# Performance work log

Hardware: AMD Instinct MI355X
Metric: run time of the kernel (lower is better)

Reference implementation:

```python
"""Hybrid decoder block: parallel head groups (Hymba-style) of forgetting attention (FoX)
and RG-LRU (Griffin/Hawk), each branch SiLU-gated (Mamba-block style, no separate MLP),
sandwich RMSNorm (Gemma-2), and gated per-layer input embeddings (Gemma-3n).

Inputs:
  x : (BATCH, SEQ, D_MODEL) float32 residual stream
  p : (DEPTH, BATCH, SEQ, 256) float32 per-layer input embeddings
  weights: see setup_inputs()
Output:
  (BATCH, SEQ, D_MODEL) float32
"""
import jax, jax.numpy as jnp
from jax import lax

D_MODEL = 1024
BATCH = 8
SEQ = 4096
DEPTH = 1

HEAD_DIM = 128
N_ATTN_HEADS = D_MODEL // HEAD_DIM
D_ATTN = N_ATTN_HEADS * HEAD_DIM
D_LRU = D_MODEL
N_LRU_BLOCKS = 8
LRU_BLOCK = D_LRU // N_LRU_BLOCKS
CONV_WIDTH = 4
LRU_C = 8.0
D_MIX = D_ATTN + D_LRU
D_PLE = 256
Q_BLOCK = 128
RMS_EPS = 1e-6
D_IN = 4 * D_ATTN + N_ATTN_HEADS + 2 * D_LRU
SPLIT_POINTS = [D_ATTN, 2 * D_ATTN, 3 * D_ATTN, 3 * D_ATTN + N_ATTN_HEADS,
                4 * D_ATTN + N_ATTN_HEADS, 4 * D_ATTN + N_ATTN_HEADS + D_LRU]


def rmsnorm(x, g):
    xf = x.astype(jnp.float32)
    y = xf * lax.rsqrt(jnp.mean(xf * xf, axis=-1, keepdims=True) + RMS_EPS) * g.astype(jnp.float32)
    return y.astype(x.dtype)


def forgetting_attention(q, k, v, f_logit):
    """q, k, v: (B, S, H, Dh); f_logit: (B, S, H). Causal softmax attention with
    logit[t, s] += c[t] - c[s], c = cumsum(log sigmoid(f_logit)). Returns (B, S, H*Dh)."""
    B, S, H, Dh = q.shape
    nblk = S // Q_BLOCK
    scale = HEAD_DIM ** -0.5
    q = q.transpose(0, 2, 1, 3)
    k = k.transpose(0, 2, 1, 3)
    v = v.transpose(0, 2, 1, 3)
    c = jnp.cumsum(jax.nn.log_sigmoid(f_logit.astype(jnp.float32)), axis=1).transpose(0, 2, 1)
    qb = q.reshape(B, H, nblk, Q_BLOCK, Dh).transpose(2, 0, 1, 3, 4)
    cb = c.reshape(B, H, nblk, Q_BLOCK).transpose(2, 0, 1, 3)
    kpos = jnp.arange(S)

    def one_block(args):
        qi, ci, bi = args
        qpos = bi * Q_BLOCK + jnp.arange(Q_BLOCK)
        s = jnp.einsum('bhqd,bhkd->bhqk', qi, k, preferred_element_type=jnp.float32) * scale
        s = s + (ci[:, :, :, None] - c[:, :, None, :])
        s = jnp.where(kpos[None, :] <= qpos[:, None], s, -jnp.inf)
        w = jax.nn.softmax(s, axis=-1)
        return jnp.einsum('bhqk,bhkd->bhqd', w.astype(v.dtype), v)

    ob = lax.map(one_block, (qb, cb, jnp.arange(nblk)))
    return ob.transpose(1, 0, 3, 2, 4).reshape(B, S, H * Dh)


def causal_depthwise_conv(x, w, b):
    """x: (B, S, C); w: (CONV_WIDTH, C); b: (C,). y_t = sum_j w[j] x_{t-3+j} + b."""
    y = lax.conv_general_dilated(
        x, w[:, None, :].astype(x.dtype), window_strides=(1,),
        padding=[(CONV_WIDTH - 1, 0)], dimension_numbers=('NWC', 'WIO', 'NWC'),
        feature_group_count=x.shape[-1])
    return y + b


def rg_lru(xc, w_r, b_r, w_i, b_i, lam):
    """Real-gated linear recurrent unit over positions. xc: (B, S, D_LRU)."""
    B, S, _ = xc.shape
    xb = xc.reshape(B, S, N_LRU_BLOCKS, LRU_BLOCK)
    r = jax.nn.sigmoid((jnp.einsum('bsnj,njk->bsnk', xb, w_r).reshape(B, S, D_LRU) + b_r).astype(jnp.float32))
    i = jax.nn.sigmoid((jnp.einsum('bsnj,njk->bsnk', xb, w_i).reshape(B, S, D_LRU) + b_i).astype(jnp.float32))
    log_a = -LRU_C * r * jax.nn.softplus(-lam.astype(jnp.float32))
    a = jnp.exp(log_a)
    u = jnp.sqrt(-jnp.expm1(2.0 * log_a)) * (i * xc.astype(jnp.float32))

    def combine(left, right):
        a_l, b_l = left
        a_r, b_r2 = right
        return a_l * a_r, a_r * b_l + b_r2

    _, h = lax.associative_scan(combine, (a, u), axis=1)
    return h.astype(xc.dtype)


def setup_inputs(seed: int = 0) -> dict:
    key = jax.random.key(seed)
    ks = jax.random.split(key, 24)
    f32 = jnp.float32
    nrm = lambda k, shape, s: jax.random.normal(k, shape, f32) * s
    x = jax.random.normal(ks[0], (BATCH, SEQ, D_MODEL), f32)
    p = jax.random.normal(ks[1], (DEPTH, BATCH, SEQ, D_PLE), f32)
    w_in = nrm(ks[2], (DEPTH, D_MODEL, D_IN), D_MODEL ** -0.5)
    b_f = jnp.linspace(1.0, 6.0, N_ATTN_HEADS, dtype=f32)[None, :] + nrm(ks[3], (DEPTH, N_ATTN_HEADS), 0.1)
    pre_gain = 1.0 + nrm(ks[4], (DEPTH, D_MODEL), 0.05)
    post_gain = 1.0 + nrm(ks[5], (DEPTH, D_MODEL), 0.05)
    conv_w = nrm(ks[6], (DEPTH, CONV_WIDTH, D_LRU), CONV_WIDTH ** -0.5)
    conv_b = nrm(ks[7], (DEPTH, D_LRU), 0.01)
    w_rgate = nrm(ks[8], (DEPTH, N_LRU_BLOCKS, LRU_BLOCK, LRU_BLOCK), LRU_BLOCK ** -0.5)
    b_rgate = nrm(ks[9], (DEPTH, D_LRU), 0.01)
    w_igate = nrm(ks[10], (DEPTH, N_LRU_BLOCKS, LRU_BLOCK, LRU_BLOCK), LRU_BLOCK ** -0.5)
    b_igate = nrm(ks[11], (DEPTH, D_LRU), 0.01)
    a_pow = jax.random.uniform(ks[12], (DEPTH, D_LRU), f32, minval=0.9, maxval=0.999)
    a0 = a_pow ** (1.0 / LRU_C)
    lru_lambda = jnp.log(a0) - jnp.log1p(-a0)
    attn_out_gain = 1.0 + nrm(ks[13], (DEPTH, D_ATTN), 0.05)
    lru_out_gain = 1.0 + nrm(ks[14], (DEPTH, D_LRU), 0.05)
    w_out = nrm(ks[15], (DEPTH, D_MIX, D_MODEL), D_MIX ** -0.5)
    w_ple = nrm(ks[16], (DEPTH, D_PLE, D_MODEL), D_PLE ** -0.5)
    ple_gain = 1.0 + nrm(ks[17], (DEPTH, D_MODEL), 0.05)
    w_ple_gate = nrm(ks[18], (DEPTH, D_MODEL, D_MODEL), D_MODEL ** -0.5)
    b_ple_gate = nrm(ks[19], (DEPTH, D_MODEL), 0.01)
    return {"x": x, "p": p, "w_in": w_in, "b_f": b_f, "pre_gain": pre_gain,
            "post_gain": post_gain, "conv_w": conv_w, "conv_b": conv_b,
            "w_rgate": w_rgate, "b_rgate": b_rgate, "w_igate": w_igate, "b_igate": b_igate,
            "lru_lambda": lru_lambda, "attn_out_gain": attn_out_gain, "lru_out_gain": lru_out_gain,
            "w_out": w_out, "w_ple": w_ple, "ple_gain": ple_gain,
            "w_ple_gate": w_ple_gate, "b_ple_gate": b_ple_gate}


def reference(x, p, w_in, b_f, pre_gain, post_gain, conv_w, conv_b, w_rgate, b_rgate,
              w_igate, b_igate, lru_lambda, attn_out_gain, lru_out_gain, w_out,
              w_ple, ple_gain, w_ple_gate, b_ple_gate):
    B, S, _ = x.shape
    h = x
    for i in range(DEPTH):
        xn = rmsnorm(h, pre_gain[i])
        z = xn @ w_in[i]
        q, k, v, fl, g_attn, x_lru, g_lru = jnp.split(z, SPLIT_POINTS, axis=-1)
        fl = fl + b_f[i]
        o_attn = forgetting_attention(q.reshape(B, S, N_ATTN_HEADS, HEAD_DIM),
                                      k.reshape(B, S, N_ATTN_HEADS, HEAD_DIM),
                                      v.reshape(B, S, N_ATTN_HEADS, HEAD_DIM), fl)
        y_attn = rmsnorm(o_attn, attn_out_gain[i]) * jax.nn.silu(g_attn)
        xc = causal_depthwise_conv(x_lru, conv_w[i], conv_b[i])
        o_lru = rg_lru(xc, w_rgate[i], b_rgate[i], w_igate[i], b_igate[i], lru_lambda[i])
        y_lru = rmsnorm(o_lru, lru_out_gain[i]) * jax.nn.silu(g_lru)
        mix = jnp.concatenate([y_attn, y_lru], axis=-1) @ w_out[i]
        h = h + rmsnorm(mix, post_gain[i])
        e = rmsnorm(p[i] @ w_ple[i], ple_gain[i])
        gate = jax.nn.sigmoid(h @ w_ple_gate[i] + b_ple_gate[i])
        h = h + gate * e
    return h
```

## Files before the change

### kernel.hip

```cpp
#include <hip/hip_runtime.h>
#include <hip/hip_bf16.h>
#include <hip/hip_cooperative_groups.h>
#include <cstdio>
#include <cstdint>
namespace cg = cooperative_groups;

#ifndef N_LAUNCHES
#define N_LAUNCHES 1
#endif

namespace pg8 {
#define PG8_LAS __attribute__((address_space(3)))
typedef unsigned short bf16_t;
typedef short bf16x8 __attribute__((ext_vector_type(8)));
typedef float f32x4 __attribute__((ext_vector_type(4)));
typedef unsigned u32x4 __attribute__((ext_vector_type(4)));
constexpr int BM = 256, BK = 64, HALF = 128, HTB = HALF * BK * 2  , STAGE_BYTES = 8 * HTB, NXCD = 8, WGM = 8;

__host__ __device__ __forceinline__ int lds_byte(int r, int c) { const int st = (r >> 4) * 2 + (c >> 5), rr = r & 15, cc = c & 31, ob = rr * 64 + cc * 2; return st * 1024 + (ob ^ (((ob >> 9) & 1) << 5)); }
__host__ __device__ __forceinline__ void stage_rc(int b, int& R, int& C) { const int st = b / 1024, sb = b % 1024, swz = sb ^ (((sb >> 9) & 1) << 5); R = (st >> 1) * 16 + swz / 64; C = (st & 1) * 32 + (swz % 64) / 2; }
__host__ __device__ __forceinline__ int perm32(int rho) { const int n = rho >> 4, i = rho & 15; return 8 * (i >> 2) + 4 * n + (i & 3); }

struct Unit { int pm, pn, ui; };
struct Gemm { const bf16_t* A; const bf16_t* A2; const bf16_t* Bt; int M, N, K, lda, nt0; };
// ... 608 lines not shown
    nloc = mine > 0u ? mine : 1u; nx = cnt > 0u ? cnt : 1u;
}

__device__ __forceinline__ void xcd_barrier(const XcdBarrier& b) {
    asm volatile("s_waitcnt vmcnt(0)" ::: "memory");
    __syncthreads();
    if (threadIdx.x == 0) {
        unsigned* bar = b.bar;
        __builtin_amdgcn_s_waitcnt(0);
        unsigned nloc = b.st[0], nx = b.st[1];
        if (nloc == 0u) { xcd_barrier_complete(bar, b.x, nloc, nx); b.st[0] = nloc; b.st[1] = nx; }
        const unsigned old = xb_add(&bar[XB_XSUB(b.x)], 1u);
        const unsigned gen = old / nloc;
        if (old + 1u == (gen + 1u) * nloc) {
            __builtin_amdgcn_fence(__ATOMIC_RELEASE, "agent");
            asm volatile("s_waitcnt vmcnt(0)" ::: "memory");
            const unsigned og = xb_add(&bar[XB_TOP], 1u);
            const unsigned tg = og / nx;
            if (og + 1u == (tg + 1u) * nx) xb_add(&bar[XB_TOPGEN], 1u);
            else XB_SPIN(xb_ld(&bar[XB_TOPGEN]) == tg, bar);
            __builtin_amdgcn_fence(__ATOMIC_ACQUIRE, "agent");
            xb_add(&bar[XB_XGEN(b.x)], 1u);
            asm volatile("s_waitcnt vmcnt(0)" ::: "memory");
        } else {
            XB_SPIN(xb_ld(&bar[XB_XGEN(b.x)]) == gen, bar);
            __builtin_amdgcn_fence(__ATOMIC_ACQUIRE, "agent");
            asm volatile("s_waitcnt vmcnt(0)" ::: "memory");
        }
    }
    __syncthreads();
}

constexpr int M = 32768, DM = 1024, SEQ = 4096, NB = 8, NH = 8, DIN = 6152, N1 = 6144, DPLE = 256;
constexpr size_t MiB = 1u << 20;
constexpr size_t WS_SSQ = 0;
constexpr size_t WS_PSA = 488 * MiB;
constexpr size_t WS_PSL = 489 * MiB;
constexpr size_t WS_PSM = 493 * MiB;
constexpr size_t WS_PSE = 495 * MiB;
constexpr size_t WS_RSX = 512 * 1024;
constexpr size_t WS_BAR = 640 * 1024, BAR_BYTES = 16384;
constexpr size_t WS_LS = 1 * MiB;
constexpr size_t WS_C = 2 * MiB;
constexpr size_t WS_WRT = 3 * MiB, WS_WIT = 3 * MiB + 256 * 1024, WS_WPLE = 3 * MiB + 512 * 1024;
constexpr size_t WS_W1 = 4 * MiB, WS_WOUT = 16 * MiB, WS_WG = 20 * MiB, WS_PB = 24 * MiB, WS_XN = 40 * MiB;
constexpr size_t WS_Q = 104 * MiB, WS_K = 168 * MiB, WS_V = 232 * MiB, WS_YA = 296 * MiB, WS_XL = 360 * MiB, WS_YL = 424 * MiB, WS_END = 497 * MiB;
constexpr size_t WS_EP = WS_Q, WS_MIX = WS_K;
constexpr int LDS_BYTES = 163840;

struct Params { const float* in[20]; float* out; unsigned char* ws; int lo, hi; };

__device__ __forceinline__ float wave_sum(float v) {
#pragma unroll
    for (int o = 1; o < 64; o <<= 1) v += __shfl_xor(v, o);
    return v;
}
__device__ __forceinline__ unsigned pk2(float lo, float hi) { return pg8::cvt_pk_bf16(lo, hi); }
typedef _Float16 h16x8 __attribute__((ext_vector_type(8)));
__device__ __forceinline__ unsigned pkh2(float lo, float hi) { return pg8::cvt_pk_f16(lo, hi); }

__device__ __forceinline__ void tr_item(const float* W, int ldw, int nblk, bf16u* WT, int Kt, int koff, int row_off, const float* ksc, bool recip, LAS float* scr, int item, int lane, bool f16out = false) {
    const int kb = item / nblk, nb = item % nblk, k0 = 64 * kb, n0 = 32 * nb;
    float wv[32];
#pragma unroll
    for (int i = 0; i < 32; ++i) wv[i] = W[(size_t)(k0 + 2 * i + (lane >> 5)) * ldw + n0 + (lane & 31)];
    if (ksc) { float sv[32];
#pragma unroll
        for (int i = 0; i < 32; ++i) sv[i] = ksc[k0 + 2 * i + (lane >> 5)];
#pragma unroll
        for (int i = 0; i < 32; ++i) wv[i] *= recip ? 1.0f / sv[i] : sv[i]; }
#pragma unroll
    for (int i = 0; i < 32; ++i) scr[(2 * i + (lane >> 5)) * 33 + (lane & 31)] = wv[i];
    LDS_WAIT(); asm volatile("" ::: "memory");
    const int c = lane & 7;
#pragma unroll
    for (int j = 0; j < 4; ++j) { const int n = (lane >> 3) + 8 * j; const LAS float* s = scr + (8 * c) * 33 + n;
        v4u o; if (f16out) { o.x = pkh2(s[0 * 33], s[1 * 33]); o.y = pkh2(s[2 * 33], s[3 * 33]); o.z = pkh2(s[4 * 33], s[5 * 33]); o.w = pkh2(s[6 * 33], s[7 * 33]); }
        else { o.x = pk2(s[0 * 33], s[1 * 33]); o.y = pk2(s[2 * 33], s[3 * 33]); o.z = pk2(s[4 * 33], s[5 * 33]); o.w = pk2(s[6 * 33], s[7 * 33]); }
        *(v4u*)(WT + (size_t)(row_off + n0 + n) * Kt + koff + k0 + 8 * c) = o; }
    LDS_WAIT(); asm volatile("" ::: "memory");
}

__device__ __forceinline__ void p0_phase(const Params& P, unsigned char* lds) {
    int tid_l = threadIdx.x; asm volatile("" : "+v"(tid_l));
    const int tid = tid_l, lane = tid & 63, wid = __builtin_amdgcn_readfirstlane(tid >> 6), G = gridDim.x;
    unsigned char* ws = P.ws;
    LAS float* scr = (LAS float*)((LAS unsigned char*)lds + wid * 8448);
    LAS float* wfl = (LAS float*)((LAS unsigned char*)lds + 67584);
    const float* w_in = P.in[2];
    { float wt[16];
#pragma unroll
      for (int j = 0; j < 16; ++j) { const int i = tid + 512 * j; wt[j] = w_in[(size_t)(i >> 3) * DIN + 3072 + (i & 7)]; }
#pragma unroll
      for (int j = 0; j < 16; ++j) { const int i = tid + 512 * j; wfl[(i & 7) * 1024 + (i >> 3)] = wt[j]; } }
    const int gid = blockIdx.x * 512 + tid, NT = G * 512;
    const int gw = blockIdx.x * 8 + wid, NGW = G * 8;
    bf16u* W1t = (bf16u*)(ws + WS_W1); bf16u* Wot = (bf16u*)(ws + WS_WOUT); bf16u* Wgt = (bf16u*)(ws + WS_WG); bf16u* Wpt = (bf16u*)(ws + WS_WPLE);
    bf16u* WrT = (bf16u*)(ws + WS_WRT); bf16u* WiT = (bf16u*)(ws + WS_WIT);
    for (int it = gw; it < 5376; it += NGW) {
        int r = it; const float* W; int ldw, nblk, Kt, koff = 0, row_off = 0, item; bf16u* WT; const float* ksc = nullptr; bool recip = false, f16o = false;
        if (r < 3072) { const int hf = r >= 1536; item = r - hf * 1536; W = w_in + hf * 3080; ldw = DIN; nblk = 96; WT = W1t; Kt = 1024; row_off = hf * 3072; }
        else if ((r -= 3072) < 1024) { const int hf = r >= 512; item = r - hf * 512; W = P.in[15] + (size_t)hf * 1024 * 1024; ldw = 1024; nblk = 32; WT = Wot; Kt = 2048; koff = hf * 1024; ksc = hf ? P.in[14] : P.in[13]; }
        else if ((r -= 1024) < 1024) { const int hf = r >= 512; item = r - hf * 512; W = P.in[18]; ldw = 1024; nblk = 32; WT = Wgt; Kt = 2048; koff = hf * 1024; ksc = hf ? P.in[5] : P.in[4]; recip = !hf; }
        else if ((r -= 1024) < 128) { item = r; W = P.in[16]; ldw = 1024; nblk = 32; WT = Wpt; Kt = 256; }
        else { r -= 128; const int gi = r >= 64; r -= gi * 64; item = r & 7; W = (gi ? P.in[10] : P.in[8]) + (r >> 3) * 16384; ldw = 128; nblk = 4; WT = gi ? WiT : WrT; Kt = 128; row_off = (r >> 3) * 128; f16o = true; }
        tr_item(W, ldw, nblk, WT, Kt, koff, row_off, ksc, recip, scr, item, lane, f16o);
    }
    { const f32x4* p4 = (const f32x4*)P.in[1]; v4u* o = (v4u*)(ws + WS_PB);
      for (int i = gid; i < M * DPLE / 8; i += 4 * NT) { f32x4 a[4], b[4];
#pragma unroll
          for (int k = 0; k < 4; ++k) { const int ii = i + k * NT; const int jj = ii < M * DPLE / 8 ? ii : i; a[k] = p4[2 * jj]; b[k] = p4[2 * jj + 1]; }
#pragma unroll
          for (int k = 0; k < 4; ++k) { const int ii = i + k * NT; if (ii < M * DPLE / 8) { v4u w; w.x = pk2(a[k][0], a[k][1]); w.y = pk2(a[k][2], a[k][3]); w.z = pk2(b[k][0], b[k][1]); w.w = pk2(b[k][2], b[k][3]); o[ii] = w; } } } }
    __syncthreads();
    const float* x = P.in[0]; bf16u* XN = (bf16u*)(ws + WS_XN); float* RSX = (float*)(ws + WS_RSX); float* LS = (float*)(ws + WS_LS);
    f32x4 pg[4];
#pragma unroll
    for (int j = 0; j < 4; ++j) pg[j] = *((const f32x4*)P.in[4] + lane + 64 * j);
    const float bfl = lane < 8 ? P.in[3][lane] : 0.f;
    for (int m0 = gw; m0 < M; m0 += 4 * NGW) {
        f32x4 vr[4][4];
#pragma unroll
        for (int rr = 0; rr < 4; ++rr) { const int mm = m0 + rr * NGW; const f32x4* xa = (const f32x4*)(x + (size_t)(mm < M ? mm : m0) * DM) + lane;
#pragma unroll
            for (int j = 0; j < 4; ++j) vr[rr][j] = xa[64 * j]; }
#pragma unroll
        for (int rr = 0; rr < 4; ++rr) {
            const int m = m0 + rr * NGW; if (m >= M) break;
            f32x4 v[4]; float ss = 0.f;
#pragma unroll
            for (int j = 0; j < 4; ++j) { v[j] = vr[rr][j]; ss += (v[j][0] * v[j][0] + v[j][1] * v[j][1]) + (v[j][2] * v[j][2] + v[j][3] * v[j][3]); }
            ss = wave_sum(ss);
            const float var = ss * (1.0f / DM) + 1e-6f, rstd = 1.0f / sqrtf(var);
            v2u* o8 = (v2u*)(XN + (size_t)m * DM) + lane;
#pragma unroll
            for (int j = 0; j < 4; ++j) { v[j] = v[j] * rstd * pg[j]; v2u w; w.x = pk2(v[j][0], v[j][1]); w.y = pk2(v[j][2], v[j][3]); o8[64 * j] = w; }
            float f[8];
#pragma unroll
            for (int h = 0; h < 8; ++h) { float a = 0.f;
#pragma unroll
                for (int j = 0; j < 4; ++j) { const f32x4 w = *(const LAS f32x4*)(wfl + h * 1024 + 256 * j + 4 * lane); a += (v[j][0] * w[0] + v[j][1] * w[1]) + (v[j][2] * w[2] + v[j][3] * w[3]); }
                f[h] = wave_sum(a); }
            float z = f[0];
#pragma unroll
            for (int h = 1; h < 8; ++h) z = (lane == h) ? f[h] : z;
            z += bfl;
            const float ls = fminf(z, 0.f) - log1pf(__expf(-fabsf(z)));
            if (lane < 8) LS[(size_t)(((m >> 12) * 8 + lane)) * SEQ + (m & 4095)] = ls;
            if (lane == 8) RSX[m] = sqrtf(var);
        }
    }
}

__device__ __forceinline__ void cumsum_phase(const Params& P) {
    int tid_l = threadIdx.x; asm volatile("" : "+v"(tid_l));
    const int tid = tid_l, lane = tid & 63, wid = tid >> 6;
    if (wid != 0) return;
    const float* LS = (const float*)(P.ws + WS_LS); float* C = (float*)(P.ws + WS_C);
    for (int bh = blockIdx.x; bh < 64; bh += gridDim.x) {
        const f32x4* src = (const f32x4*)(LS + (size_t)bh * SEQ + lane * 64); f32x4 v[16]; double tot = 0.0;
#pragma unroll
        for (int i = 0; i < 16; ++i) { v[i] = src[i]; tot += ((double)v[i][0] + (double)v[i][1]) + ((double)v[i][2] + (double)v[i][3]); }
        double inc = tot;
#pragma unroll
        for (int o = 1; o < 64; o <<= 1) { const double t = __shfl_up(inc, o); if (lane >= o) inc += t; }
        double run = inc - tot; constexpr double NRS = -11.313708498984761;
        f32x4* dst = (f32x4*)(C + (size_t)bh * SEQ + lane * 64);
#pragma unroll
        for (int i = 0; i < 16; ++i) { f32x4 o; run += (double)v[i][0]; o[0] = (float)(run * NRS); run += (double)v[i][1]; o[1] = (float)(run * NRS); run += (double)v[i][2]; o[2] = (float)(run * NRS); run += (double)v[i][3]; o[3] = (float)(run * NRS); dst[i] = o; }
    }
}

#define XSWZ(row, colB) ((row) * 256 + ((colB) ^ (((row) & 7) << 4)))
__device__ __forceinline__ int crow16(int r, int hi) { return (r & 3) + 8 * (r >> 2) + 4 * hi; }
__device__ __forceinline__ void lru_phase(const Params& P, unsigned char* lds_g, const bool dry) {
    int tid_l = threadIdx.x; asm volatile("" : "+v"(tid_l));
    const int tid = tid_l, lane = tid & 63, wid = __builtin_amdgcn_readfirstlane(tid >> 6), r32 = lane & 31, hi = lane >> 5;
    LAS unsigned char* lds = (LAS unsigned char*)lds_g;
    LAS unsigned char* XC = lds;
    LAS float* AS = (LAS float*)(lds + 65536);
    LAS float* US = (LAS float*)(lds + 98304);
    LAS float* SEG = (LAS float*)(lds + 131072); LAS float* CW = SEG + 2048; LAS unsigned char* WRS = lds + 141824; LAS unsigned char* WIS = lds + 150016;
    const bf16u* XL = (const bf16u*)(P.ws + WS_XL); bf16u* YL = (bf16u*)(P.ws + WS_YL); float* psl = (float*)(P.ws + WS_PSL);
    const bf16u* WrT = (const bf16u*)(P.ws + WS_WRT); const bf16u* WiT = (const bf16u*)(P.ws + WS_WIT);
    const int cgp = tid & 15, run = tid >> 4;
    const int ch = tid & 31, seg = tid >> 5;
    const int otok = tid >> 1, ohalf = tid & 1;
    for (int item = blockIdx.x; item < 256; item += gridDim.x) {
        const int jq = (item >> 3) & 3, grp = (item & 7) | ((item >> 5) << 3), b = grp >> 3, n = grp & 7;
        __syncthreads();
        for (int i = tid; i < 640; i += 512) CW[i] = i < 512 ? P.in[6][(i >> 7) * 1024 + n * 128 + (i & 127)] : P.in[7][n * 128 + (i - 512)];
        { const int wrow = tid >> 4, wch = tid & 15; const size_t o = (size_t)(n * 128 + jq * 32 + wrow) * 128 + wch * 8;
          *(LAS v4u*)(WRS + XSWZ(wrow, wch * 16)) = *(const v4u*)(WrT + o); *(LAS v4u*)(WIS + XSWZ(wrow, wch * 16)) = *(const v4u*)(WiT + o); }
        const int co = n * 128 + jq * 32 + ch;
        constexpr float L2E = 1.4426950408889634f;
        const float sp8 = 8.0f * log1pf(__expf(-P.in[12][co])), cbr = -P.in[9][co] * L2E, cbi = -P.in[11][co] * L2E, k1 = -sp8 * L2E, k2 = -2.0f * sp8;
        float carry = 0.f;
        const char* xlb = (const char*)(XL + (size_t)(b * SEQ) * DM + n * 128);
        char* ylb = (char*)(YL + (size_t)(b * SEQ) * DM + n * 128 + jq * 32);
        const unsigned xoff = (unsigned)((run * 8) * DM + cgp * 8) * 2u, yoff = (unsigned)(otok * DM + ohalf * 16) * 2u;
        v4u rows[11];
#pragma unroll
        for (int i = 0; i < 11; ++i) { const int s = run * 8 - 3 + i; const unsigned o = (unsigned)((s < 0 ? 0 : s) * DM + cgp * 8) * 2u; v4u v = *(const v4u*)(xlb + o); if (s < 0) v = (v4u){0u, 0u, 0u, 0u}; rows[i] = v; }
        __syncthreads();
        h16x8 w8[4], bb8;
#pragma unroll
        for (int j = 0; j < 4; ++j) { const f32x4 a = *(const LAS f32x4*)(CW + j * 128 + cgp * 8), c = *(const LAS f32x4*)(CW + j * 128 + cgp * 8 + 4);
            w8[j] = (h16x8){(_Float16)a[0], (_Float16)a[1], (_Float16)a[2], (_Float16)a[3], (_Float16)c[0], (_Float16)c[1], (_Float16)c[2], (_Float16)c[3]}; }
        { const f32x4 a = *(const LAS f32x4*)(CW + 512 + cgp * 8), c = *(const LAS f32x4*)(CW + 512 + cgp * 8 + 4);
            bb8 = (h16x8){(_Float16)a[0], (_Float16)a[1], (_Float16)a[2], (_Float16)a[3], (_Float16)c[0], (_Float16)c[1], (_Float16)c[2], (_Float16)c[3]}; }
#pragma unroll 1
        for (int chunk = 0; chunk < 16; ++chunk) {
            const int t0 = chunk * 256;
            LAS float* SEGA = SEG + (chunk & 1) * 1024; LAS float* SEGB = SEGA + 512;
            int tz = tid; asm volatile("" : "+v"(tz));
            const int lane = tz & 63, r32 = lane & 31, hi = lane >> 5, cgp = tz & 15, run = tz >> 4, ch = tz & 31, seg = tz >> 5, otok = tz >> 1, ohalf = tz & 1;
            const unsigned xoff = (unsigned)((run * 8) * DM + cgp * 8) * 2u, yoff = (unsigned)(otok * DM + ohalf * 16) * 2u;
#ifdef NO_PREF
            if (chunk > 0) {
#pragma unroll
                for (int i = 0; i < 11; ++i) rows[i] = *(const v4u*)(xlb + (xoff + (unsigned)((t0 + i - 3) * DM * 2)));
            }
#endif
            {
#pragma unroll
              for (int hf = 0; hf < 2; ++hf) { h16x8 y8[4];
#pragma unroll
                  for (int tk = 0; tk < 4; ++tk) y8[tk] = bb8;
#pragma unroll
                  for (int i = 0; i < 7; ++i) { const h16x8 x8 = __builtin_bit_cast(h16x8, rows[hf * 4 + i]);
#pragma unroll
                      for (int tk = 0; tk < 4; ++tk) { const int j = i - tk; if (j >= 0 && j < 4) y8[tk] = w8[j] * x8 + y8[tk]; } }
#pragma unroll
                  for (int tk = 0; tk < 4; ++tk) *(LAS v4u*)(XC + XSWZ(run * 8 + hf * 4 + tk, cgp * 16)) = __builtin_bit_cast(v4u, y8[tk]); } }
#ifndef NO_PREF
            if (chunk + 1 < 16) {
#pragma unroll
                for (int i = 0; i < 11; ++i) rows[i] = *(const v4u*)(xlb + (xoff + (unsigned)((t0 + 256 + i - 3) * DM * 2)));
            }
#endif
            LDS_WAIT();
            f32x16 R = {}, I = {};
#pragma unroll
            for (int kk = 0; kk < 8; ++kk) { const h16x8 a = *(const LAS h16x8*)(XC + XSWZ(wid * 32 + r32, (kk * 16 + hi * 8) * 2));
                const h16x8 wr_ = *(const LAS h16x8*)(WRS + XSWZ(r32, (kk * 16 + hi * 8) * 2)), wi_ = *(const LAS h16x8*)(WIS + XSWZ(r32, (kk * 16 + hi * 8) * 2));
                R = __builtin_amdgcn_mfma_f32_32x32x16_f16(a, wr_, R, 0, 0, 0); I = __builtin_amdgcn_mfma_f32_32x32x16_f16(a, wi_, I, 0, 0, 0); }
            const unsigned yo = yoff + (unsigned)(t0 * DM * 2);
            const v4u g0 = *(const v4u*)(ylb + yo), g1 = *(const v4u*)(ylb + yo + 16);
            { typedef float f32x2 __attribute__((ext_vector_type(2)));
              const int colB = (jq * 32 + r32) * 2; const f32x2 one2 = (f32x2){1.0f, 1.0f};
#pragma unroll
              for (int r = 0; r < 16; r += 2) { const int tok = wid * 32 + crow16(r, hi);
                const f32x2 rr = (f32x2){R[r], R[r + 1]}, ii = (f32x2){I[r], I[r + 1]};
                const unsigned short xb0 = *(const LAS unsigned short*)(XC + XSWZ(tok, colB & ~15) + (colB & 15)), xb1 = *(const LAS unsigned short*)(XC + XSWZ(tok + 1, colB & ~15) + (colB & 15));
                const f32x2 xcv = (f32x2){(float)__builtin_bit_cast(_Float16, xb0), (float)__builtin_bit_cast(_Float16, xb1)};
                f32x2 t1 = rr * (-L2E) + cbr, t2 = ii * (-L2E) + cbi;
                t1.x = fminf(t1.x, 60.f); t1.y = fminf(t1.y, 60.f); t2.x = fminf(t2.x, 60.f); t2.y = fminf(t2.y, 60.f);
                const f32x2 e1 = (f32x2){__builtin_amdgcn_exp2f(t1.x), __builtin_amdgcn_exp2f(t1.y)}, e2 = (f32x2){__builtin_amdgcn_exp2f(t2.x), __builtin_amdgcn_exp2f(t2.y)};
                const f32x2 d1 = e1 + one2, d2 = e2 + one2, dd = d1 * d2;
                const f32x2 rinv = (f32x2){__builtin_amdgcn_rcpf(dd.x), __builtin_amdgcn_rcpf(dd.y)}, rg = rinv * d2, ig = rinv * d1;
                const f32x2 la2 = rg * k1, x = rg * k2;
                const f32x2 a = (f32x2){__builtin_amdgcn_exp2f(la2.x), __builtin_amdgcn_exp2f(la2.y)};
                f32x2 pz = x * (1.0f / 720.0f) + (1.0f / 120.0f); pz = pz * x + (1.0f / 24.0f); pz = pz * x + (1.0f / 6.0f); pz = pz * x + 0.5f; pz = pz * x + one2;
                const f32x2 ms = -(x * pz), mb = one2 - a * a;
                const f32x2 m2 = (f32x2){x.x > -0.25f ? ms.x : mb.x, x.y > -0.25f ? ms.y : mb.y};
                const f32x2 u = (f32x2){__builtin_amdgcn_sqrtf(m2.x), __builtin_amdgcn_sqrtf(m2.y)} * ig * xcv;
                AS[tok * 32 + r32] = a.x; US[tok * 32 + r32] = u.x; AS[(tok + 1) * 32 + r32] = a.y; US[(tok + 1) * 32 + r32] = u.y; } }
            LDS_WAIT();
            float av[16], uv[16];
#pragma unroll
            for (int i = 0; i < 16; ++i) { av[i] = AS[(seg * 16 + i) * 32 + ch]; uv[i] = US[(seg * 16 + i) * 32 + ch]; }
            { float A = 1.f, h = 0.f;
#pragma unroll
              for (int i = 0; i < 16; ++i) { h = av[i] * h + uv[i]; A *= av[i]; }
              SEGA[seg * 32 + ch] = A; SEGB[seg * 32 + ch] = h; }
            asm volatile("s_waitcnt lgkmcnt(0)\n\ts_barrier" ::: "memory");
            { float sa[16], sb[16];
#pragma unroll
              for (int s = 0; s < 16; ++s) { sa[s] = SEGA[s * 32 + ch]; sb[s] = SEGB[s * 32 + ch]; }
              float c = carry, cin = carry;
#pragma unroll
              for (int s = 0; s < 16; ++s) { cin = (s == seg) ? c : cin; c = sa[s] * c + sb[s]; }
              carry = c;
              float h = cin;
#pragma unroll
              for (int i = 0; i < 16; ++i) { h = av[i] * h + uv[i]; US[(seg * 16 + i) * 32 + ch] = h; } }
            LDS_WAIT();
            { const LAS f32x4* hp = (const LAS f32x4*)(US + otok * 32 + ohalf * 16); const f32x4 h0 = hp[0], h1 = hp[1], h2 = hp[2], h3 = hp[3];
              float s2 = (h0[0] * h0[0] + h0[1] * h0[1]) + (h0[2] * h0[2] + h0[3] * h0[3]) + (h1[0] * h1[0] + h1[1] * h1[1]) + (h1[2] * h1[2] + h1[3] * h1[3])
                       + (h2[0] * h2[0] + h2[1] * h2[1]) + (h2[2] * h2[2] + h2[3] * h2[3]) + (h3[0] * h3[0] + h3[1] * h3[1]) + (h3[2] * h3[2] + h3[3] * h3[3]);
              v4u o0, o1;
              o0.x = pk2(h0[0] * pg8::bf_lo(g0.x), h0[1] * pg8::bf_hi(g0.x)); o0.y = pk2(h0[2] * pg8::bf_lo(g0.y), h0[3] * pg8::bf_hi(g0.y));
              o0.z = pk2(h1[0] * pg8::bf_lo(g0.z), h1[1] * pg8::bf_hi(g0.z)); o0.w = pk2(h1[2] * pg8::bf_lo(g0.w), h1[3] * pg8::bf_hi(g0.w));
              o1.x = pk2(h2[0] * pg8::bf_lo(g1.x), h2[1] * pg8::bf_hi(g1.x)); o1.y = pk2(h2[2] * pg8::bf_lo(g1.y), h2[3] * pg8::bf_hi(g1.y));
              o1.z = pk2(h3[0] * pg8::bf_lo(g1.z), h3[1] * pg8::bf_hi(g1.z)); o1.w = pk2(h3[2] * pg8::bf_lo(g1.w), h3[3] * pg8::bf_hi(g1.w));
              s2 += __shfl_xor(s2, 1);
              if (!dry) { *(v4u*)(ylb + yo) = o0; *(v4u*)(ylb + yo + 16) = o1;
                if (ohalf == 0) psl[(size_t)(n * 4 + jq) * M + b * SEQ + t0 + otok] = s2; } }
        }
    }
    __syncthreads();
}

__device__ __forceinline__ void attn_phase(const Params& P, unsigned char* lds_g, const int dry) {
    using namespace att;
    typedef __hip_bfloat16 T;
    char* lds = (char*)lds_g;
    const T* Qb = (const T*)(P.ws + WS_Q); const T* Kb = (const T*)(P.ws + WS_K); const T* Vb = (const T*)(P.ws + WS_V); T* YA = (T*)(P.ws + WS_YA);
    const float* Cb = (const float*)(P.ws + WS_C); float* psa = (float*)(P.ws + WS_PSA);
    constexpr int order = ORDER_PAIRED | ORDER_XCD, nqb = SQ / QB, nramp = nqb, nx = (nramp + 1) / 2, total = nx * B * H;
    const int stride = gridDim.x;
    int L = blockIdx.x; if (L >= total) return;
#define MKREF(it_, pass_) ({ const int qb_ = (pass_) ? (it_).qb1 : (it_).qb0; const int b_ = (it_).bh >> 3, h_ = (it_).bh & 7; BlockRef<T, T> r_; \
        r_.Q = Qb + ((size_t)(it_).bh * SQ + (size_t)qb_ * QB) * D; r_.K = Kb + (size_t)(dry == 2 ? 0 : (it_).bh) * SKV * D; r_.V = Vb + (size_t)(dry == 2 ? 0 : (it_).bh) * SKV * D; \
        r_.O = YA + ((size_t)(b_ * SQ + qb_ * QB)) * OP + h_ * D; r_.C = Cb + (size_t)(it_).bh * SQ; r_.SSQ = psa + (size_t)h_ * M + b_ * SQ + qb_ * QB; r_.P0 = qb_ * QB; r_.dry = dry; r_; })
    SwaItem it = swa_decode(L, B, H, HKV, nqb, nx, nramp, order); int pass = 0;
    BlockRef<T, T> cur = MKREF(it, 0);
    Seam<T> S;
    causal_swa_prime<T, T>(cur, WINDOW, lds, S);
    for (;;) {
        const bool more_pass = pass == 0 && it.qb1 != it.qb0, more_item = L + stride < total, last = !more_pass && !more_item;
        SwaItem itn = it; int passn = pass + 1, Ln = L;
        if (!more_pass) { passn = 0; Ln = more_item ? L + stride : L; itn = swa_decode(Ln, B, H, HKV, nqb, nx, nramp, order); }
        const BlockRef<T, T> nxt = last ? cur : MKREF(itn, passn);
        causal_swa_block<T, T>(cur, nxt, SKV, WINDOW, lds, S);
        if (last) break;
        cur = nxt; it = itn; pass = passn; L = Ln;
    }
#undef MKREF
}

__global__ void __launch_bounds__(512, 2) fwd_mega(Params P) {
    extern __shared__ __attribute__((aligned(16))) unsigned char lds[];
    const int lo = P.lo, hi = P.hi;
    unsigned char* ws = P.ws;
    volatile LAS unsigned* xst = (volatile LAS unsigned*)((LAS unsigned char*)lds + (LDS_BYTES - 64));
    if (threadIdx.x < 2) xst[threadIdx.x] = 0u;
    __syncthreads();
    XcdBarrier xbar; xbar.bar = (unsigned*)(ws + WS_BAR); xbar.x = 0; xbar.st = xst;
    if (hi - lo > 1) xbar = xcd_barrier_post((unsigned*)(ws + WS_BAR), xst);
    if (lo < 0) cg::this_grid().sync();
    pg8::bf16_t* XN = (pg8::bf16_t*)(ws + WS_XN);
#ifndef PH_MASK
#define PH_MASK 31
#endif
#define IN(k) (((PH_MASK >> (k)) & 1) && lo <= (k) && (k) < hi)
#define SEAM(k) do { if (IN(k) && IN((k) + 1)) { xcd_barrier(xbar); } } while (0)
#ifndef PROBE_PHASE
#define PROBE_PHASE -1
#endif
    const float* psa = (const float*)(ws + WS_PSA); const float* psl = (const float*)(ws + WS_PSL); float* psm = (float*)(ws + WS_PSM); float* pse = (float*)(ws + WS_PSE); float* dummyf = (float*)(ws + WS_V);
    if (IN(0)) {
#pragma unroll 1
        for (int rp = (PROBE_PHASE == 0 ? 0 : 1); rp < 2; ++rp) { p0_phase(P, lds); __syncthreads(); } }
    SEAM(0);
    if (IN(1)) {
        cumsum_phase(P);
        static_assert(WS_K - WS_Q == 64 * MiB && WS_V - WS_K == 64 * MiB && WS_YA - WS_V == 64 * MiB && WS_XL - WS_YA == 64 * MiB && WS_YL - WS_XL == 64 * MiB, "region map");
#pragma unroll 1
        for (int rp = (PROBE_PHASE == 1 ? 0 : 1); rp < 2; ++rp) {
        pg8::Gemm g{XN, XN, (const pg8::bf16_t*)(ws + WS_W1), M, N1, DM, DM, DM / 64}; pg8::StaticOrder S; S.init(M, N1, gridDim.x, (int)blockIdx.x);
        pg8::EpiIn E{(pg8::bf16_t*)(ws + WS_Q)};
        pg8::gemm_phase<pg8::EpiIn, pg8::StaticOrder, true, true>((PG8_LAS unsigned char*)lds, g, S, E); }
    }
    SEAM(1);
    if (IN(2)) {
#pragma unroll 1
        for (int rp = (PROBE_PHASE == 2 ? 0 : 1); rp < 2; ++rp) lru_phase(P, lds, rp == 0);
#pragma unroll 1
        for (int rp = (PROBE_PHASE == 3 ? 0 : 1); rp < 2; ++rp) attn_phase(P, lds, rp == 0 ? 1 : 0);
    }
    SEAM(2);
    if (IN(3)) {
#pragma unroll 1
        for (int rp = (PROBE_PHASE == 4 ? 0 : 1); rp < 2; ++rp) {
        { pg8::Gemm g{(const pg8::bf16_t*)(ws + WS_PB), (const pg8::bf16_t*)(ws + WS_PB), (const pg8::bf16_t*)(ws + WS_WPLE), M, DM, DPLE, DPLE, DPLE / 64}; pg8::StaticOrder S; S.init(M, DM, gridDim.x, (int)blockIdx.x);
          pg8::EpiPle E{(pg8::bf16_t*)(ws + (rp ? WS_EP : WS_XL)), rp ? pse : dummyf};
          pg8::gemm_phase<pg8::EpiPle, pg8::StaticOrder, true, true>((PG8_LAS unsigned char*)lds, g, S, E); }
        { pg8::Gemm g{(const pg8::bf16_t*)(ws + WS_YA), (const pg8::bf16_t*)(ws + WS_YL), (const pg8::bf16_t*)(ws + WS_WOUT), M, DM, 2 * DM, DM, DM / 64}; pg8::StaticOrder S; S.init(M, DM, gridDim.x, (int)blockIdx.x);
          PG8_LAS float* scm = (PG8_LAS float*)((PG8_LAS unsigned char*)lds + 131072); PG8_LAS float* sce = scm + 2048;
          { pg8::Unit uu; for (int i = 0; i < 8 && S.next(i, uu); ++i) if (threadIdx.x < 256) { const int r = uu.pm * 256 + threadIdx.x; float sa = 0.f, sl = 0.f;
#pragma unroll
                for (int k = 0; k < 8; ++k) sa += psa[(size_t)k * M + r];
#pragma unroll
                for (int k = 0; k < 32; ++k) sl += psl[(size_t)k * M + r];
                const float ra = pg8::rstd_of(sa), rl = pg8::rstd_of(sl);
                scm[i * 256 + threadIdx.x] = ra / rl; sce[i * 256 + threadIdx.x] = rl; } }
          __syncthreads();
          pg8::EpiOut E{(pg8::bf16_t*)(ws + (rp ? WS_MIX : WS_XL)), scm, sce, rp ? psm : dummyf};
          pg8::gemm_phase<pg8::EpiOut, pg8::StaticOrder, true, true>((PG8_LAS unsigned char*)lds, g, S, E); } }
    }
    SEAM(3);
    if (IN(4)) {
#pragma unroll 1
        for (int rp = (PROBE_PHASE == 5 ? 0 : 1); rp < 2; ++rp) {
        pg8::Gemm g{XN, (const pg8::bf16_t*)(ws + WS_MIX), (const pg8::bf16_t*)(ws + WS_WG), M, DM, 2 * DM, DM, DM / 64}; pg8::StaticOrder S; S.init(M, DM, gridDim.x, (int)blockIdx.x);
        PG8_LAS float* scm = (PG8_LAS float*)((PG8_LAS unsigned char*)lds + 131072); PG8_LAS float* sce = scm + 2048; PG8_LAS float* scr = sce + 2048;
        { pg8::Unit uu; const float* rsxp = (const float*)(ws + WS_RSX);
          for (int i = 0; i < 8 && S.next(i, uu); ++i) if (threadIdx.x < 256) { const int r = uu.pm * 256 + threadIdx.x; float sm = 0.f, se = 0.f;
#pragma unroll
              for (int k = 0; k < 16; ++k) { sm += psm[(size_t)k * M + r]; se += pse[(size_t)k * M + r]; }
              const float rm = pg8::rstd_of(sm);
              scm[i * 256 + threadIdx.x] = rsxp[r] / rm; sce[i * 256 + threadIdx.x] = rm; scr[i * 256 + threadIdx.x] = pg8::rstd_of(se); } }
        __syncthreads();
        pg8::EpiFin E{P.in[0], scm, sce, scr, P.in[19], P.in[5], P.in[17],
                      (const pg8::bf16_t*)(ws + WS_MIX), (const pg8::bf16_t*)(ws + WS_EP), rp ? P.out : (float*)(ws + WS_V)};
        pg8::gemm_phase<pg8::EpiFin, pg8::StaticOrder, true, true>((PG8_LAS unsigned char*)lds, g, S, E); }
    }
#undef IN
#undef SEAM
}

#if PROBE_PHASE >= 10
__global__ void __launch_bounds__(512, 2) probe_kernel(Params P) {
    extern __shared__ __attribute__((aligned(16))) unsigned char lds[];
#if PROBE_PHASE == 10
    p0_phase(P, lds);
#elif PROBE_PHASE == 17
    attn_phase(P, lds, 2);
#elif PROBE_PHASE == 18
    attn_phase(P, lds, 1);
#elif PROBE_PHASE == 13
    attn_phase(P, lds, 0);
#elif PROBE_PHASE == 14
    { unsigned char* ws = P.ws; pg8::Gemm g{(const pg8::bf16_t*)(ws + WS_PB), (const pg8::bf16_t*)(ws + WS_PB), (const pg8::bf16_t*)(ws + WS_WPLE), M, DM, DPLE, DPLE, DPLE / 64}; pg8::StaticOrder S; S.init(M, DM, gridDim.x, (int)blockIdx.x);
      pg8::EpiPle E{(pg8::bf16_t*)(ws + WS_V), (float*)(ws + WS_XL)};
      pg8::gemm_phase<pg8::EpiPle, pg8::StaticOrder, true, true>((PG8_LAS unsigned char*)lds, g, S, E); }
#elif PROBE_PHASE == 15
    { unsigned char* ws = P.ws; const float* psa = (const float*)(ws + WS_PSA); const float* psl = (const float*)(ws + WS_PSL);
      pg8::Gemm g{(const pg8::bf16_t*)(ws + WS_YA), (const pg8::bf16_t*)(ws + WS_YL), (const pg8::bf16_t*)(ws + WS_WOUT), M, DM, 2 * DM, DM, DM / 64}; pg8::StaticOrder S; S.init(M, DM, gridDim.x, (int)blockIdx.x);
      PG8_LAS float* scm = (PG8_LAS float*)((PG8_LAS unsigned char*)lds + 131072); PG8_LAS float* sce = scm + 2048;
      { pg8::Unit uu; for (int i = 0; i < 8 && S.next(i, uu); ++i) if (threadIdx.x < 256) { const int r = uu.pm * 256 + threadIdx.x; float sa = 0.f, sl = 0.f; for (int k = 0; k < 8; ++k) sa += psa[(size_t)k * M + r]; for (int k = 0; k < 32; ++k) sl += psl[(size_t)k * M + r];
            const float ra = pg8::rstd_of(sa), rl = pg8::rstd_of(sl); scm[i * 256 + threadIdx.x] = ra / rl; sce[i * 256 + threadIdx.x] = rl; } }
      __syncthreads();
      pg8::EpiOut E{(pg8::bf16_t*)(ws + WS_XL), scm, sce, (float*)(ws + WS_V)};
      pg8::gemm_phase<pg8::EpiOut, pg8::StaticOrder, true, true>((PG8_LAS unsigned char*)lds, g, S, E); }
#endif
}
#endif
extern "C" void kernel_launch(void* const* d_in, const int* in_sizes, int n_in, void* d_out, int out_size, void* d_ws, size_t ws_size, hipStream_t stream) {
    static int grid = 0;
    if (grid == 0) {
        if (n_in != 20 || in_sizes[0] != M * DM || out_size != M * DM || ws_size < WS_END) { fprintf(stderr, "kernel_launch: shape mismatch (n_in %d, in0 %d, out %d, ws %zu)\n", n_in, n_in > 0 ? in_sizes[0] : -1, out_size, ws_size); grid = -1; return; }
        int dev = 0, cus = 0, per_cu = 0;
        (void)hipGetDevice(&dev); (void)hipDeviceGetAttribute(&cus, hipDeviceAttributeMultiprocessorCount, dev);
        if (hipFuncSetAttribute((const void*)fwd_mega, hipFuncAttributeMaxDynamicSharedMemorySize, LDS_BYTES) != hipSuccess) { fprintf(stderr, "kernel_launch: hipFuncSetAttribute failed\n"); grid = -1; return; }
        if (hipOccupancyMaxActiveBlocksPerMultiprocessor(&per_cu, (const void*)fwd_mega, 512, LDS_BYTES) != hipSuccess || per_cu < 1) { fprintf(stderr, "kernel_launch: occupancy query says %d\n", per_cu); per_cu = 1; }
        (void)hipGetLastError();
        grid = cus * per_cu; if (grid <= 0) grid = 256;
        if (grid < 64) { fprintf(stderr, "kernel_launch: grid %d < 64 workgroups: the per-workgroup row-scale tables hold at most 8 units\n", grid); grid = -1; return; }
    }
    if (grid < 0) return;
    Params p{};
    for (int i = 0; i < 20; ++i) p.in[i] = (const float*)d_in[i];
    p.out = (float*)d_out; p.ws = (unsigned char*)d_ws;
#if N_LAUNCHES == 1
    p.lo = 0; p.hi = 5;
    if (hipMemsetAsync((char*)d_ws + WS_BAR, 0, BAR_BYTES, stream) != hipSuccess) { fprintf(stderr, "kernel_launch: memset failed\n"); return; }
    void* args[] = {&p};
    hipError_t e = hipLaunchCooperativeKernel((const void*)fwd_mega, dim3(grid), dim3(512), args, LDS_BYTES, stream);
    if (e != hipSuccess) fprintf(stderr, "cooperative launch failed: %s (grid %d)\n", hipGetErrorString(e), grid);
#if PROBE_PHASE >= 10
    (void)hipFuncSetAttribute((const void*)probe_kernel, hipFuncAttributeMaxDynamicSharedMemorySize, LDS_BYTES);
    hipLaunchKernelGGL(probe_kernel, dim3(grid), dim3(512), LDS_BYTES, stream, p);
#endif
#else
    for (int ph = 0; ph < 5; ++ph) { p.lo = ph; p.hi = ph + 1; hipLaunchKernelGGL(fwd_mega, dim3(grid), dim3(512), LDS_BYTES, stream, p); }
#endif
}
```

Before: 1.249 ms.

## Parallelize cumsum across all waves and restructure LRU gate/scan data flow

The forget-gate cumsum now uses all 8 waves per block, with LDS-shared wave totals, instead of a single wave loading 64 values per lane. In the LRU phase, raw MFMA gate outputs are staged to LDS first, and each thread then computes the gates for its own segment/channel while fusing the local scan. This drops the av/uv register arrays, and the conv weights are reloaded from LDS per chunk instead of kept live. The aim is lower register pressure and shorter serial cumsum work, at the cost of extra LDS traffic and barriers.

```diff
diff --git a/kernel.hip b/kernel.hip
--- a/kernel.hip
+++ b/kernel.hip
@@ -784,22 +784,28 @@
     }
 }
 
-__device__ __forceinline__ void cumsum_phase(const Params& P) {
+__device__ __forceinline__ void cumsum_phase(const Params& P, unsigned char* lds_g) {
     int tid_l = threadIdx.x; asm volatile("" : "+v"(tid_l));
     const int tid = tid_l, lane = tid & 63, wid = tid >> 6;
-    if (wid != 0) return;
     const float* LS = (const float*)(P.ws + WS_LS); float* C = (float*)(P.ws + WS_C);
+    LAS double* wtot = (LAS double*)((LAS unsigned char*)lds_g);
     for (int bh = blockIdx.x; bh < 64; bh += gridDim.x) {
-        const f32x4* src = (const f32x4*)(LS + (size_t)bh * SEQ + lane * 64); f32x4 v[16]; double tot = 0.0;
-#pragma unroll
-        for (int i = 0; i < 16; ++i) { v[i] = src[i]; tot += ((double)v[i][0] + (double)v[i][1]) + ((double)v[i][2] + (double)v[i][3]); }
+        const f32x4* src = (const f32x4*)(LS + (size_t)bh * SEQ + tid * 8); const f32x4 v0 = src[0], v1 = src[1];
+        const double tot = (((double)v0[0] + (double)v0[1]) + ((double)v0[2] + (double)v0[3])) + (((double)v1[0] + (double)v1[1]) + ((double)v1[2] + (double)v1[3]));
         double inc = tot;
 #pragma unroll
         for (int o = 1; o < 64; o <<= 1) { const double t = __shfl_up(inc, o); if (lane >= o) inc += t; }
-        double run = inc - tot; constexpr double NRS = -11.313708498984761;
-        f32x4* dst = (f32x4*)(C + (size_t)bh * SEQ + lane * 64);
-#pragma unroll
-        for (int i = 0; i < 16; ++i) { f32x4 o; run += (double)v[i][0]; o[0] = (float)(run * NRS); run += (double)v[i][1]; o[1] = (float)(run * NRS); run += (double)v[i][2]; o[2] = (float)(run * NRS); run += (double)v[i][3]; o[3] = (float)(run * NRS); dst[i] = o; }
+        if (lane == 63) wtot[wid] = inc;
+        __syncthreads();
+        double base = 0.0;
+#pragma unroll
+        for (int w = 0; w < 8; ++w) base += (w < wid) ? wtot[w] : 0.0;
+        double run = base + inc - tot; constexpr double NRS = -11.313708498984761;
+        f32x4 o0, o1;
+        run += (double)v0[0]; o0[0] = (float)(run * NRS); run += (double)v0[1]; o0[1] = (float)(run * NRS); run += (double)v0[2]; o0[2] = (float)(run * NRS); run += (double)v0[3]; o0[3] = (float)(run * NRS);
+        run += (double)v1[0]; o1[0] = (float)(run * NRS); run += (double)v1[1]; o1[1] = (float)(run * NRS); run += (double)v1[2]; o1[2] = (float)(run * NRS); run += (double)v1[3]; o1[3] = (float)(run * NRS);
+        f32x4* dst = (f32x4*)(C + (size_t)bh * SEQ + tid * 8); dst[0] = o0; dst[1] = o1;
+        __syncthreads();
     }
 }
 
@@ -835,12 +841,6 @@
 #pragma unroll
         for (int i = 0; i < 11; ++i) { const int s = run * 8 - 3 + i; const unsigned o = (unsigned)((s < 0 ? 0 : s) * DM + cgp * 8) * 2u; v4u v = *(const v4u*)(xlb + o); if (s < 0) v = (v4u){0u, 0u, 0u, 0u}; rows[i] = v; }
         __syncthreads();
-        h16x8 w8[4], bb8;
-#pragma unroll
-        for (int j = 0; j < 4; ++j) { const f32x4 a = *(const LAS f32x4*)(CW + j * 128 + cgp * 8), c = *(const LAS f32x4*)(CW + j * 128 + cgp * 8 + 4);
-            w8[j] = (h16x8){(_Float16)a[0], (_Float16)a[1], (_Float16)a[2], (_Float16)a[3], (_Float16)c[0], (_Float16)c[1], (_Float16)c[2], (_Float16)c[3]}; }
-        { const f32x4 a = *(const LAS f32x4*)(CW + 512 + cgp * 8), c = *(const LAS f32x4*)(CW + 512 + cgp * 8 + 4);
-            bb8 = (h16x8){(_Float16)a[0], (_Float16)a[1], (_Float16)a[2], (_Float16)a[3], (_Float16)c[0], (_Float16)c[1], (_Float16)c[2], (_Float16)c[3]}; }
 #pragma unroll 1
         for (int chunk = 0; chunk < 16; ++chunk) {
             const int t0 = chunk * 256;
@@ -855,6 +855,12 @@
             }
 #endif
             {
+              h16x8 w8[4], bb8; asm volatile("" ::: "memory");
+#pragma unroll
+              for (int j = 0; j < 4; ++j) { const f32x4 a = *(const LAS f32x4*)(CW + j * 128 + cgp * 8), c = *(const LAS f32x4*)(CW + j * 128 + cgp * 8 + 4);
+                  w8[j] = (h16x8){(_Float16)a[0], (_Float16)a[1], (_Float16)a[2], (_Float16)a[3], (_Float16)c[0], (_Float16)c[1], (_Float16)c[2], (_Float16)c[3]}; }
+              { const f32x4 a = *(const LAS f32x4*)(CW + 512 + cgp * 8), c = *(const LAS f32x4*)(CW + 512 + cgp * 8 + 4);
+                  bb8 = (h16x8){(_Float16)a[0], (_Float16)a[1], (_Float16)a[2], (_Float16)a[3], (_Float16)c[0], (_Float16)c[1], (_Float16)c[2], (_Float16)c[3]}; }
 #pragma unroll
               for (int hf = 0; hf < 2; ++hf) { h16x8 y8[4];
 #pragma unroll
@@ -877,13 +883,17 @@
             for (int kk = 0; kk < 8; ++kk) { const h16x8 a = *(const LAS h16x8*)(XC + XSWZ(wid * 32 + r32, (kk * 16 + hi * 8) * 2));
                 const h16x8 wr_ = *(const LAS h16x8*)(WRS + XSWZ(r32, (kk * 16 + hi * 8) * 2)), wi_ = *(const LAS h16x8*)(WIS + XSWZ(r32, (kk * 16 + hi * 8) * 2));
                 R = __builtin_amdgcn_mfma_f32_32x32x16_f16(a, wr_, R, 0, 0, 0); I = __builtin_amdgcn_mfma_f32_32x32x16_f16(a, wi_, I, 0, 0, 0); }
+#pragma unroll
+            for (int r = 0; r < 16; ++r) { const int tok = wid * 32 + crow16(r, hi); AS[tok * 32 + r32] = R[r]; US[tok * 32 + r32] = I[r]; }
+            LDS_WAIT();
             const unsigned yo = yoff + (unsigned)(t0 * DM * 2);
             const v4u g0 = *(const v4u*)(ylb + yo), g1 = *(const v4u*)(ylb + yo + 16);
             { typedef float f32x2 __attribute__((ext_vector_type(2)));
-              const int colB = (jq * 32 + r32) * 2; const f32x2 one2 = (f32x2){1.0f, 1.0f};
-#pragma unroll
-              for (int r = 0; r < 16; r += 2) { const int tok = wid * 32 + crow16(r, hi);
-                const f32x2 rr = (f32x2){R[r], R[r + 1]}, ii = (f32x2){I[r], I[r + 1]};
+              const int colB = (jq * 32 + ch) * 2; float A = 1.f, h = 0.f;
+              const f32x2 one2 = (f32x2){1.0f, 1.0f};
+#pragma unroll 2
+              for (int i = 0; i < 16; i += 2) { const int tok = seg * 16 + i;
+                const f32x2 rr = (f32x2){AS[tok * 32 + ch], AS[(tok + 1) * 32 + ch]}, ii = (f32x2){US[tok * 32 + ch], US[(tok + 1) * 32 + ch]};
                 const unsigned short xb0 = *(const LAS unsigned short*)(XC + XSWZ(tok, colB & ~15) + (colB & 15)), xb1 = *(const LAS unsigned short*)(XC + XSWZ(tok + 1, colB & ~15) + (colB & 15));
                 const f32x2 xcv = (f32x2){(float)__builtin_bit_cast(_Float16, xb0), (float)__builtin_bit_cast(_Float16, xb1)};
                 f32x2 t1 = rr * (-L2E) + cbr, t2 = ii * (-L2E) + cbi;
@@ -897,14 +907,8 @@
                 const f32x2 ms = -(x * pz), mb = one2 - a * a;
                 const f32x2 m2 = (f32x2){x.x > -0.25f ? ms.x : mb.x, x.y > -0.25f ? ms.y : mb.y};
                 const f32x2 u = (f32x2){__builtin_amdgcn_sqrtf(m2.x), __builtin_amdgcn_sqrtf(m2.y)} * ig * xcv;
-                AS[tok * 32 + r32] = a.x; US[tok * 32 + r32] = u.x; AS[(tok + 1) * 32 + r32] = a.y; US[(tok + 1) * 32 + r32] = u.y; } }
-            LDS_WAIT();
-            float av[16], uv[16];
-#pragma unroll
-            for (int i = 0; i < 16; ++i) { av[i] = AS[(seg * 16 + i) * 32 + ch]; uv[i] = US[(seg * 16 + i) * 32 + ch]; }
-            { float A = 1.f, h = 0.f;
-#pragma unroll
-              for (int i = 0; i < 16; ++i) { h = av[i] * h + uv[i]; A *= av[i]; }
+                AS[tok * 32 + ch] = a.x; US[tok * 32 + ch] = u.x; AS[(tok + 1) * 32 + ch] = a.y; US[(tok + 1) * 32 + ch] = u.y;
+                h = a.x * h + u.x; h = a.y * h + u.y; A *= a.x * a.y; }
               SEGA[seg * 32 + ch] = A; SEGB[seg * 32 + ch] = h; }
             asm volatile("s_waitcnt lgkmcnt(0)\n\ts_barrier" ::: "memory");
             { float sa[16], sb[16];
@@ -915,8 +919,8 @@
               for (int s = 0; s < 16; ++s) { cin = (s == seg) ? c : cin; c = sa[s] * c + sb[s]; }
               carry = c;
               float h = cin;
-#pragma unroll
-              for (int i = 0; i < 16; ++i) { h = av[i] * h + uv[i]; US[(seg * 16 + i) * 32 + ch] = h; } }
+#pragma unroll 4
+              for (int i = 0; i < 16; ++i) { const int idx = (seg * 16 + i) * 32 + ch; h = AS[idx] * h + US[idx]; US[idx] = h; } }
             LDS_WAIT();
             { const LAS f32x4* hp = (const LAS f32x4*)(US + otok * 32 + ohalf * 16); const f32x4 h0 = hp[0], h1 = hp[1], h2 = hp[2], h3 = hp[3];
               float s2 = (h0[0] * h0[0] + h0[1] * h0[1]) + (h0[2] * h0[2] + h0[3] * h0[3]) + (h1[0] * h1[0] + h1[1] * h1[1]) + (h1[2] * h1[2] + h1[3] * h1[3])
@@ -987,7 +991,7 @@
         for (int rp = (PROBE_PHASE == 0 ? 0 : 1); rp < 2; ++rp) { p0_phase(P, lds); __syncthreads(); } }
     SEAM(0);
     if (IN(1)) {
-        cumsum_phase(P);
+        cumsum_phase(P, lds);
         static_assert(WS_K - WS_Q == 64 * MiB && WS_V - WS_K == 64 * MiB && WS_YA - WS_V == 64 * MiB && WS_XL - WS_YA == 64 * MiB && WS_YL - WS_XL == 64 * MiB, "region map");
 #pragma unroll 1
         for (int rp = (PROBE_PHASE == 1 ? 0 : 1); rp < 2; ++rp) {
```

Measured after the change: 1.241 ms. No clear change (-0.6%).
